# Kernel optimization log

Measured on AMD Instinct MI355X. Metric: run time of the kernel, lower is better.

Reference implementation:

```python
"""Two-layer hybrid bidirectional encoder trunk applied to two request groups with shared weights.

Layer 0: bidirectional Griffin recurrent block (centred width-4 depthwise conv + forward and backward RG-LRU scans).
Layer 1: windowed grouped-query attention (|i-j| <= 128) with a learned per-head sink logit and a T5 relative-position bias.
Every layer: post-norm DeepNorm residual x <- LN(alpha*x + mixer(x)), then x <- LN(alpha*x + SwiGLU(x)).

Inputs:  x_prompt (BATCH, SEQ, D_MODEL), x_sample (DEC_BATCH, DEC_SEQ, D_MODEL), weights.
Outputs: (y_prompt (BATCH, SEQ, D_MODEL), y_sample (DEC_BATCH, DEC_SEQ, D_MODEL)).
"""
import math
import jax, jax.numpy as jnp
from jax import lax
import numpy as np

D_MODEL = 2048
BATCH = 1
SEQ = 8192
DEPTH = 2
DEC_BATCH = 4
DEC_SEQ = 2048

N_MIXERS = 2
N_LRU_LAYERS = (DEPTH + 1) // 2
N_ATTN_LAYERS = DEPTH // 2
D_RNN = D_MODEL
LRU_BLOCKS = 16
LRU_BW = D_RNN // LRU_BLOCKS
CONV_W = 4
LRU_C = 8.0
HEAD_DIM = 128
N_HEADS = D_MODEL // HEAD_DIM
N_KV = 4
GROUP = N_HEADS // N_KV
WINDOW = 128
BLOCK = 128
QKV_DIM = (N_HEADS + 2 * N_KV) * HEAD_DIM
NUM_BUCKETS = 32
MAX_DISTANCE = 128
D_FF = int(math.ceil(8 * D_MODEL / 3 / 256) * 256)
ALPHA = (2 * DEPTH) ** 0.25
BETA = (8 * DEPTH) ** -0.25
LN_EPS = 1e-5
NEG = -1e30


def layer_norm(x, g, b):
    xf = x.astype(jnp.float32)
    mu = xf.mean(-1, keepdims=True)
    var = jnp.mean(jnp.square(xf - mu), -1, keepdims=True)
    y = (xf - mu) * lax.rsqrt(var + LN_EPS)
    return (y * g.astype(jnp.float32) + b.astype(jnp.float32)).astype(x.dtype)


def swiglu(x, w_gu, w_down):
    gu = x @ w_gu
    g, u = gu[..., :D_FF], gu[..., D_FF:]
    return (jax.nn.silu(g) * u) @ w_down


def centred_depthwise_conv(x, w, b):
    S = x.shape[1]
    left = CONV_W // 2
    xp = jnp.pad(x, ((0, 0), (left, CONV_W - 1 - left), (0, 0)))
    y = b
    for k in range(CONV_W):
        y = y + xp[:, k:k + S] * w[k]
    return y


def _lin_combine(c1, c2):
    a1, b1 = c1
    a2, b2 = c2
    return a1 * a2, a2 * b1 + b2


def linear_recurrence(a, b, reverse):
    return lax.associative_scan(_lin_combine, (a, b), reverse=reverse, axis=1)[1]


def rglru_block(x, w_in, conv_w, conv_b, gate_w, gate_b, lam, w_out):
    B, S, _ = x.shape
    proj = x @ w_in
    y_branch = jax.nn.gelu(proj[..., :D_RNN])
    xr = centred_depthwise_conv(proj[..., D_RNN:], conv_w, conv_b)
    xb = xr.reshape(B, S, LRU_BLOCKS, LRU_BW)
    g = jnp.einsum('bsni,egnio->egbsno', xb, gate_w) + gate_b[:, :, None, None]
    g = jax.nn.sigmoid(g.astype(jnp.float32)).reshape(2, 2, B, S, D_RNN)
    r, i = g[:, 0], g[:, 1]
    log_a = -LRU_C * r * jax.nn.softplus(-lam.astype(jnp.float32))[:, None, None, :]
    a = jnp.exp(log_a)
    u = jnp.sqrt(-jnp.expm1(2.0 * log_a)) * i * xr.astype(jnp.float32)[None]
    h = linear_recurrence(a[0], u[0], False) + linear_recurrence(a[1], u[1], True)
    return (y_branch * h.astype(x.dtype)) @ w_out


def t5_bucket(rel):
    nb = NUM_BUCKETS // 2
    ret = (rel > 0).astype(np.int32) * nb
    n = np.abs(rel)
    max_exact = nb // 2
    nn = np.maximum(n, 1).astype(np.float32)
    large = max_exact + (np.log(nn / max_exact) / math.log(MAX_DISTANCE / max_exact) * (nb - max_exact)).astype(np.int32)
    large = np.minimum(large, nb - 1)
    return (ret + np.where(n < max_exact, n, large)).astype(np.int32)


def band_structure(S):
    nblk = S // BLOCK
    q = np.arange(BLOCK)[:, None]
    c = np.arange(3 * BLOCK)[None, :]
    rel = c - BLOCK - q
    band = np.abs(rel) <= WINDOW
    key_abs = (np.arange(nblk)[:, None] - 1) * BLOCK + np.arange(3 * BLOCK)[None, :]
    key_ok = (key_abs >= 0) & (key_abs < S)
    mask = band[None] & key_ok[:, None, :]
    return mask, t5_bucket(rel)


def _key_windows(t, B, nblk):
    tp = jnp.pad(t, ((0, 0), (BLOCK, BLOCK), (0, 0), (0, 0)))
    tb = tp.reshape(B, nblk + 2, BLOCK, N_KV, HEAD_DIM)
    return jnp.concatenate([tb[:, :-2], tb[:, 1:-1], tb[:, 2:]], axis=2)


def windowed_gqa(x, w_qkv, sink, w_out, rel_bias):
    B, S, _ = x.shape
    nblk = S // BLOCK
    mask, bucket = band_structure(S)
    qkv = x @ w_qkv
    q = qkv[..., :N_HEADS * HEAD_DIM].reshape(B, nblk, BLOCK, N_KV, GROUP, HEAD_DIM) * (HEAD_DIM ** -0.5)
    k = qkv[..., N_HEADS * HEAD_DIM:(N_HEADS + N_KV) * HEAD_DIM].reshape(B, S, N_KV, HEAD_DIM)
    v = qkv[..., (N_HEADS + N_KV) * HEAD_DIM:].reshape(B, S, N_KV, HEAD_DIM)
    kw = _key_windows(k, B, nblk)
    vw = _key_windows(v, B, nblk)
    bias = jnp.transpose(rel_bias[bucket], (2, 0, 1)).reshape(N_KV, GROUP, BLOCK, 3 * BLOCK)
    logits = jnp.einsum('bnqkgd,bnckd->bnkgqc', q, kw).astype(jnp.float32) + bias.astype(jnp.float32)
    logits = jnp.where(mask[None, :, None, None], logits, NEG)
    s = sink.reshape(N_KV, GROUP).astype(jnp.float32)[None, None, :, :, None, None]
    m = jnp.maximum(logits.max(-1, keepdims=True), s)
    p = jnp.exp(logits - m)
    p = p / (p.sum(-1, keepdims=True) + jnp.exp(s - m))
    o = jnp.einsum('bnkgqc,bnckd->bnqkgd', p.astype(vw.dtype), vw).reshape(B, S, N_HEADS * HEAD_DIM)
    return o @ w_out


def trunk(x, lru_w_in, lru_conv_w, lru_conv_b, lru_gate_w, lru_gate_b, lru_lambda, lru_w_out,
          attn_w_qkv, attn_sink, attn_w_out, rel_bias, ffn_w_gu, ffn_w_down, ln_g, ln_b):
    for l in range(DEPTH):
        j = l // N_MIXERS
        if l % N_MIXERS == 0:
            h = rglru_block(x, lru_w_in[j], lru_conv_w[j], lru_conv_b[j], lru_gate_w[j],
                            lru_gate_b[j], lru_lambda[j], lru_w_out[j])
        else:
            h = windowed_gqa(x, attn_w_qkv[j], attn_sink[j], attn_w_out[j], rel_bias)
        x = layer_norm(ALPHA * x + h, ln_g[l, 0], ln_b[l, 0])
        x = layer_norm(ALPHA * x + swiglu(x, ffn_w_gu[l], ffn_w_down[l]), ln_g[l, 1], ln_b[l, 1])
    return x


def setup_inputs(seed: int = 0) -> dict:
    key = jax.random.key(seed)
    ks = jax.random.split(key, 20)
    nrm = jax.random.normal
    f32 = jnp.float32
    u = jax.random.uniform(ks[7], (N_LRU_LAYERS, 2, D_RNN), f32, 0.9, 0.999)
    s = u ** (1.0 / LRU_C)
    return {
        'x_prompt': nrm(ks[0], (BATCH, SEQ, D_MODEL), f32),
        'x_sample': nrm(ks[1], (DEC_BATCH, DEC_SEQ, D_MODEL), f32),
        'lru_w_in': nrm(ks[2], (N_LRU_LAYERS, D_MODEL, 2 * D_RNN), f32) * D_MODEL ** -0.5,
        'lru_conv_w': nrm(ks[3], (N_LRU_LAYERS, CONV_W, D_RNN), f32) * CONV_W ** -0.5,
        'lru_conv_b': nrm(ks[4], (N_LRU_LAYERS, D_RNN), f32) * 0.01,
        'lru_gate_w': nrm(ks[5], (N_LRU_LAYERS, 2, 2, LRU_BLOCKS, LRU_BW, LRU_BW), f32) * LRU_BW ** -0.5,
        'lru_gate_b': nrm(ks[6], (N_LRU_LAYERS, 2, 2, LRU_BLOCKS, LRU_BW), f32) * 0.01,
        'lru_lambda': jnp.log(s) - jnp.log1p(-s),
        'lru_w_out': nrm(ks[8], (N_LRU_LAYERS, D_RNN, D_MODEL), f32) * (D_RNN ** -0.5 * BETA),
        'attn_w_qkv': nrm(ks[9], (N_ATTN_LAYERS, D_MODEL, QKV_DIM), f32) * D_MODEL ** -0.5,
        'attn_sink': nrm(ks[10], (N_ATTN_LAYERS, N_HEADS), f32) * 0.5,
        'attn_w_out': nrm(ks[11], (N_ATTN_LAYERS, N_HEADS * HEAD_DIM, D_MODEL), f32) * ((N_HEADS * HEAD_DIM) ** -0.5 * BETA),
        'rel_bias': nrm(ks[12], (NUM_BUCKETS, N_HEADS), f32) * 0.2,
        'ffn_w_gu': nrm(ks[13], (DEPTH, D_MODEL, 2 * D_FF), f32) * D_MODEL ** -0.5,
        'ffn_w_down': nrm(ks[14], (DEPTH, D_FF, D_MODEL), f32) * (D_FF ** -0.5 * BETA),
        'ln_g': 1.0 + 0.02 * nrm(ks[15], (DEPTH, 2, D_MODEL), f32),
        'ln_b': 0.02 * nrm(ks[16], (DEPTH, 2, D_MODEL), f32),
    }


def reference(x_prompt, x_sample, lru_w_in, lru_conv_w, lru_conv_b, lru_gate_w, lru_gate_b, lru_lambda,
              lru_w_out, attn_w_qkv, attn_sink, attn_w_out, rel_bias, ffn_w_gu, ffn_w_down, ln_g, ln_b):
    y_prompt = trunk(x_prompt, lru_w_in, lru_conv_w, lru_conv_b, lru_gate_w, lru_gate_b, lru_lambda, lru_w_out,
                     attn_w_qkv, attn_sink, attn_w_out, rel_bias, ffn_w_gu, ffn_w_down, ln_g, ln_b)
    y_sample = trunk(x_sample, lru_w_in, lru_conv_w, lru_conv_b, lru_gate_w, lru_gate_b, lru_lambda, lru_w_out,
                     attn_w_qkv, attn_sink, attn_w_out, rel_bias, ffn_w_gu, ffn_w_down, ln_g, ln_b)
    return (y_prompt, y_sample)
```

## Files before the change

### kernel.hip

```cpp
#include <hip/hip_runtime.h>
#include <hip/hip_cooperative_groups.h>
#include <cstdio>
namespace cg = cooperative_groups;

#define LAS __attribute__((address_space(3)))
typedef _Float16 h16;
typedef _Float16 f16x8 __attribute__((ext_vector_type(8)));
typedef _Float16 f16x4 __attribute__((ext_vector_type(4)));
typedef _Float16 f16x2 __attribute__((ext_vector_type(2)));
typedef float f32x4 __attribute__((ext_vector_type(4)));
typedef float f32x2 __attribute__((ext_vector_type(2)));
typedef unsigned u32x4 __attribute__((ext_vector_type(4)));
typedef unsigned u32x2 __attribute__((ext_vector_type(2)));

constexpr int NT = 16384, DM = 2048, DFF = 5632, NQKV = 3072;
constexpr float ALPHA = 1.41421356237309515f;
constexpr float LN_EPS = 1e-5f;
constexpr int LDS_STAGE = 131072, LDS_VEC = LDS_STAGE + 16, LDS_BYTES = LDS_VEC + 16384;

constexpr size_t SZ_WIN = (size_t)4096 * 2048 * 2, SZ_WSQ = (size_t)2048 * 2048 * 2, SZ_WGU = (size_t)11264 * 2048 * 2, SZ_WDN = (size_t)2048 * 5632 * 2, SZ_WQKV = (size_t)3072 * 2048 * 2;
constexpr size_t OFF_WIN = 0, OFF_WOUT0 = OFF_WIN + SZ_WIN, OFF_WGU0 = OFF_WOUT0 + SZ_WSQ, OFF_WDN0 = OFF_WGU0 + SZ_WGU, OFF_WQKV = OFF_WDN0 + SZ_WDN,
                 OFF_WAO = OFF_WQKV + SZ_WQKV, OFF_WGU1 = OFF_WAO + SZ_WSQ, OFF_WDN1 = OFF_WGU1 + SZ_WGU, OFF_GT = OFF_WDN1 + SZ_WDN;
constexpr size_t SZ_GT = (size_t)16 * 4 * 128 * 128 * 2, SZ_AGG = (size_t)128 * 2 * 2048 * 4;
constexpr size_t OFF_AGGA = OFF_GT + SZ_GT, OFF_AGGH = OFF_AGGA + SZ_AGG, OFF_CARRY = OFF_AGGH + SZ_AGG, OFF_BAR = OFF_CARRY + SZ_AGG, OFF_STATS = OFF_BAR + 16384, OFF_VEC = OFF_STATS + 524288, OFF_XH = OFF_VEC + 262144;
constexpr size_t ZERO_BYTES = 16384 + 524288 + 262144;
constexpr int VEC_GU0 = 0, VEC_GU1 = 2 * 11264, VEC_QKV = 4 * 11264;
constexpr size_t SZ_ACT = (size_t)NT * DM * 2;
constexpr size_t OFF_R = OFF_XH + SZ_ACT;
constexpr size_t WS_END = OFF_R + 5 * SZ_ACT;

struct Params {
    const float *x_prompt, *x_sample, *lru_w_in, *lru_conv_w, *lru_conv_b, *lru_gate_w, *lru_gate_b, *lru_lambda, *lru_w_out,
                *attn_w_qkv, *attn_sink, *attn_w_out, *rel_bias, *ffn_w_gu, *ffn_w_down, *ln_g, *ln_b;
    float* out; unsigned char* ws;
};

template <class T> __device__ __forceinline__ T* lnd(T* p) { asm volatile("" : "+s"(p)); return p; }
__device__ __forceinline__ int lnd_tid() { int t = threadIdx.x; asm volatile("" : "+v"(t)); return t; }
#define GAS __attribute__((address_space(1)))
__device__ __forceinline__ f32x4 ldg4(const float* p) { return *(const GAS f32x4*)(p); }
__device__ __forceinline__ f32x2 ldg2(const float* p) { return *(const GAS f32x2*)(p); }
__device__ __forceinline__ void stg4(float* p, f32x4 v) { *(GAS f32x4*)p = v; }
__device__ __forceinline__ void stg4h(h16* p, u32x4 v) { *(GAS u32x4*)p = v; }
__device__ __forceinline__ void lds_barrier() { asm volatile("s_waitcnt lgkmcnt(0)\n\ts_barrier" ::: "memory"); }
__device__ __forceinline__ unsigned pk2(float a, float b) { f16x2 v; v.x = (h16)a; v.y = (h16)b; return __builtin_bit_cast(unsigned, v); }
__device__ __forceinline__ float fast_rcp(float x) { return __builtin_amdgcn_rcpf(x); }
__device__ __forceinline__ float sigmoidf_(float x) { return fast_rcp(1.0f + __expf(-x)); }
__device__ __forceinline__ float gelu_tanh(float x) { const float y = 1.5957691216057308f * (x + 0.044715f * x * x * x); return x * fast_rcp(1.0f + __expf(-y)); }
__device__ __forceinline__ float silu_(float x) { return x * fast_rcp(1.0f + __expf(-x)); }
__device__ __forceinline__ void seq_bounds(int t, int& s0, int& s1) { if (t < 8192) { s0 = 0; s1 = 8192; } else { s0 = 8192 + ((t - 8192) >> 11 << 11); s1 = s0 + 2048; } }

namespace pg8 {
constexpr int BM = 256, BK = 64, HALF = 128, HTB = HALF * BK * 2, NXCD = 8, WGM = 8;
__device__ __forceinline__ int lds_byte(int r, int c) { const int st = (r >> 4) * 2 + (c >> 5), rr = r & 15, cc = c & 31, ob = rr * 64 + cc * 2; return st * 1024 + (ob ^ (((ob >> 9) & 1) << 5)); }
__device__ __forceinline__ void stage_rc(int b, int& R, int& C) { const int st = b / 1024, sb = b % 1024, swz = sb ^ (((sb >> 9) & 1) << 5); R = (st >> 1) * 16 + swz / 64; C = (st & 1) * 32 + (swz % 64) / 2; }
__device__ __forceinline__ int perm32(int rho) { const int n = rho >> 4, i = rho & 15; return 8 * (i >> 2) + 4 * n + (i & 3); }
struct Unit { int pm, pn; };
struct Gemm { const h16* A; const h16* Bt; int M, N, K; };
struct StaticOrder {
    int nM, nN, nwg, G, c;
    __device__ void init(int M, int N, int G_, int c_) { nM = M / BM; nN = N / BM; nwg = nM * nN; G = G_; c = c_; }
    __device__ bool next(int i, Unit& u) const {
        const long L = (long)i * G + c; if (L >= nwg) return false;
        int wgid = (int)L; { const int q = nwg / NXCD, r = nwg % NXCD, xcd = wgid % NXCD, off = wgid / NXCD; wgid = (xcd < r ? xcd * (q + 1) : r * (q + 1) + (xcd - r) * q) + off; }
        const int nig = WGM * nN, gid = wgid / nig, fm = gid * WGM, gsz = (nM - fm) < WGM ? (nM - fm) : WGM;
        u.pm = fm + ((wgid % nig) % gsz); u.pn = (wgid % nig) / gsz; return true;
    }
};


__device__ __forceinline__ void row_mu_rstd(const float* stats, int row, float& mu, float& rs) {
    const f32x2 st = ldg2(stats + 2 * (size_t)row); mu = st.x * (1.0f / DM); rs = rsqrtf(fmaxf(st.y * (1.0f / DM) - mu * mu, 0.f) + LN_EPS); }
__device__ __forceinline__ void rows_mu_rstd(const float* stats, int row0, float (&mu)[2][4], float (&rs)[2][4]) {
    f32x2 st[8];
#pragma unroll
    for (int i = 0; i < 8; ++i) st[i] = ldg2(stats + 2 * (size_t)(row0 + (i >> 2) * 128 + (i & 3) * 16));
// ... 361 lines not shown
    conv_matrix<0, false>(p.ffn_w_down + (size_t)5632 * 2048, 5632, 2048, (h16*)(ws + OFF_WDN1), L, nullptr, nullptr, nullptr, nullptr, rot);
    for (int tile = blockIdx.x; tile < 256; tile += gridDim.x) {
        const int mat = tile >> 2, sub = tile & 3, ti = sub >> 1, to = sub & 1;
        const int eg = mat >> 4, n = mat & 15;
        conv_tile<false>(p.lru_gate_w + (size_t)mat * 16384 + (size_t)(ti * 64) * 128 + to * 64, 128,
                  (h16*)(ws + OFF_GT) + (size_t)(n * 4 + eg) * 16384 + (size_t)(to * 64) * 128 + ti * 64, 128, L, nullptr, nullptr, nullptr, nullptr);
    }
    h16* xh = (h16*)(ws + OFF_XH);
    const size_t nchunk = (size_t)NT * DM / 8, half = (size_t)8192 * DM / 8;
    const size_t stride = (size_t)gridDim.x * 512;
    for (size_t i = (size_t)blockIdx.x * 512 + lnd_tid(); i < nchunk; i += 4 * stride) {
        f32x4 a[4], b[4];
#pragma unroll
        for (int q = 0; q < 4; ++q) { const size_t k = i + q * stride; const float* sp = (k < half) ? p.x_prompt + k * 8 : p.x_sample + (k - half) * 8; a[q] = ldg4(sp); b[q] = ldg4(sp + 4); }
#pragma unroll
        for (int q = 0; q < 4; ++q) { const size_t k = i + q * stride;
            u32x4 w; w.x = pk2(a[q].x, a[q].y); w.y = pk2(a[q].z, a[q].w); w.z = pk2(b[q].x, b[q].y); w.w = pk2(b[q].z, b[q].w);
            *(GAS u32x4*)(xh + k * 8) = w; }
    }
}

constexpr int XR_LD = 136;
__device__ __forceinline__ float one_minus_exp2la(float la, float a) {
    const float y = 2.0f * la;
    const float poly = -y * (1.0f + y * (0.5f + y * (1.0f / 6.0f + y * (1.0f / 24.0f + y * (1.0f / 120.0f + y * (1.0f / 720.0f))))));
    return (y > -0.25f) ? poly : (1.0f - a * a);
}
__device__ __forceinline__ f32x4 exp2v(f32x4 x) { f32x4 r; r[0] = __builtin_amdgcn_exp2f(x[0]); r[1] = __builtin_amdgcn_exp2f(x[1]); r[2] = __builtin_amdgcn_exp2f(x[2]); r[3] = __builtin_amdgcn_exp2f(x[3]); return r; }
__device__ __forceinline__ f32x4 rcpv(f32x4 x) { f32x4 r; r[0] = __builtin_amdgcn_rcpf(x[0]); r[1] = __builtin_amdgcn_rcpf(x[1]); r[2] = __builtin_amdgcn_rcpf(x[2]); r[3] = __builtin_amdgcn_rcpf(x[3]); return r; }
__device__ __forceinline__ void gate_au(f32x4 ar, f32x4 ai, float gbr, float gbi, float nsp, f32x4 xv, f32x4& a, f32x4& u) {
    const float L2E = 1.4426950408889634f;
    const f32x4 rg = rcpv(exp2v(ar * (-L2E) + (-L2E * gbr)) + 1.0f), ig = rcpv(exp2v(ai * (-L2E) + (-L2E * gbi)) + 1.0f);
    const f32x4 la = rg * nsp; a = exp2v(la * L2E);
    const f32x4 y = la + la;
    const f32x4 poly = -y * (y * (y * (y * (y * (y * (1.0f / 720.0f) + (1.0f / 120.0f)) + (1.0f / 24.0f)) + (1.0f / 6.0f)) + 0.5f) + 1.0f);
    f32x4 polyp = poly, dir = 1.0f - a * a;
    asm volatile("" : "+v"(polyp), "+v"(dir));
    f32x4 om;
#pragma unroll
    for (int j = 0; j < 4; ++j) om[j] = (y[j] > -0.25f) ? polyp[j] : dir[j];
    f32x4 sq; sq[0] = __builtin_amdgcn_sqrtf(om[0]); sq[1] = __builtin_amdgcn_sqrtf(om[1]); sq[2] = __builtin_amdgcn_sqrtf(om[2]); sq[3] = __builtin_amdgcn_sqrtf(om[3]);
    u = sq * ig * xv;
}
__device__ void lru_local_phase(const Params& p, unsigned char* ldsb) {
    unsigned char* ws = lnd(p.ws);
    const GAS h16* xpre = (const GAS h16*)(ws + OFF_R + SZ_ACT);
    GAS h16* HL = (GAS h16*)(ws + OFF_R + 2 * SZ_ACT); GAS h16* PF = (GAS h16*)(ws + OFF_R + 3 * SZ_ACT); GAS h16* PB = (GAS h16*)(ws + OFF_R + 4 * SZ_ACT);
    GAS float* aggA = (GAS float*)(ws + OFF_AGGA); GAS float* aggH = (GAS float*)(ws + OFF_AGGH);
    const GAS h16* Gt = (const GAS h16*)(ws + OFF_GT);
    h16* xr = (h16*)ldsb;
    const int tid = lnd_tid(), w = tid >> 6, lane = tid & 63, fr = lane & 15, fq = lane >> 4;
    const int nblk = blockIdx.x >> 4, tile0 = (blockIdx.x & 15) * 8;
    const int cl = 16 * w + fr, c = 128 * nblk + cl;
    float gb[4], nsp[2];
#pragma unroll
    for (int eg = 0; eg < 4; ++eg) gb[eg] = ((const GAS float*)p.lru_gate_b)[(eg * 16 + nblk) * 128 + cl];
#pragma unroll
    for (int e = 0; e < 2; ++e) { const float x = -((const GAS float*)p.lru_lambda)[e * 2048 + c]; nsp[e] = -8.0f * (fmaxf(x, 0.f) + log1pf(expf(-fabsf(x)))); }
    const int cg8 = (tid & 15) * 8, tg = tid >> 4;

    f16x8 pre[7];
#define LRU_PRELOAD(tile_) do { const int t0_ = (tile_) * 128; int s0_, s1_; seq_bounds(t0_, s0_, s1_); _Pragma("unroll") for (int i = 0; i < 7; ++i) { \
        const int tr = t0_ + 4 * tg - 2 + i; pre[i] = (f16x8){0, 0, 0, 0, 0, 0, 0, 0}; \
        if (tr >= s0_ && tr < s1_) pre[i] = *(const GAS f16x8*)(xpre + (size_t)tr * DM + 128 * nblk + cg8); } } while (0)
    LRU_PRELOAD(tile0);
    for (int it = 0; it < 8; ++it) {
        const int tile = tile0 + it, t0 = tile * 128;
        {
            float cw[4][8], cb[8];
            { const float* cbp = p.lru_conv_b + 128 * nblk + cg8; const f32x4 b0 = ldg4(cbp), b1 = ldg4(cbp + 4);
#pragma unroll
              for (int j = 0; j < 4; ++j) { cb[j] = b0[j]; cb[4 + j] = b1[j]; }
#pragma unroll
              for (int k = 0; k < 4; ++k) { const float* wp = p.lru_conv_w + k * 2048 + 128 * nblk + cg8; const f32x4 w0 = ldg4(wp), w1 = ldg4(wp + 4);
#pragma unroll
                  for (int j = 0; j < 4; ++j) { cw[k][j] = w0[j]; cw[k][4 + j] = w1[j]; } } }
            float o[4][8];
#pragma unroll
            for (int j = 0; j < 4; ++j)
#pragma unroll
                for (int q = 0; q < 8; ++q) o[j][q] = cb[q];
#pragma unroll
            for (int i = 0; i < 7; ++i) {
                const f16x8 v = pre[i];
#pragma unroll
                for (int j = 0; j < 4; ++j) { const int k = i - j; if (k >= 0 && k < 4) {
#pragma unroll
                        for (int q = 0; q < 8; ++q) o[j][q] += cw[k][q] * (float)v[q]; } }
            }
#pragma unroll
            for (int j = 0; j < 4; ++j) { u32x4 wv; wv.x = pk2(o[j][0], o[j][1]); wv.y = pk2(o[j][2], o[j][3]); wv.z = pk2(o[j][4], o[j][5]); wv.w = pk2(o[j][6], o[j][7]);
                *(u32x4*)(xr + (4 * tg + j) * XR_LD + cg8) = wv; }
        }
        lds_barrier();
        float* hfl = (float*)(ldsb + 128 * XR_LD * 2);
        const size_t tg0 = (size_t)(t0 >> 2);
        {
            float Prun = 1.f, hrun = 0.f;
            f16x8 Bf[2][4];
#pragma unroll
            for (int eg = 0; eg < 2; ++eg)
#pragma unroll
                for (int ks = 0; ks < 4; ++ks) Bf[eg][ks] = *(const GAS f16x8*)(Gt + ((size_t)(nblk * 4 + eg) * 128 + cl) * 128 + 32 * ks + 8 * fq);
#pragma unroll
            for (int m = 0; m < 8; ++m) {
                f32x4 ar = {0.f, 0.f, 0.f, 0.f}, ai = {0.f, 0.f, 0.f, 0.f};
#pragma unroll
                for (int ks = 0; ks < 4; ++ks) { const f16x8 Af = *(const f16x8*)(xr + (16 * m + fr) * XR_LD + 32 * ks + 8 * fq);
                    ar = __builtin_amdgcn_mfma_f32_16x16x32_f16(Af, Bf[0][ks], ar, 0, 0, 0); ai = __builtin_amdgcn_mfma_f32_16x16x32_f16(Af, Bf[1][ks], ai, 0, 0, 0); }
                f32x4 xv, a, u;
#pragma unroll
                for (int r = 0; r < 4; ++r) xv[r] = (float)xr[(16 * m + 4 * fq + r) * XR_LD + cl];
                gate_au(ar, ai, gb[0], gb[1], nsp[0], xv, a, u);
                float A = (a[0] * a[1]) * (a[2] * a[3]); float H = u[0]; H = a[1] * H + u[1]; H = a[2] * H + u[2]; H = a[3] * H + u[3];
                { const float A1 = __shfl(A, (lane - 16) & 63), H1 = __shfl(H, (lane - 16) & 63); if (fq >= 1) { H = A * H1 + H; A = A1 * A; } }
                { const float A2 = __shfl(A, (lane - 32) & 63), H2 = __shfl(H, (lane - 32) & 63); if (fq >= 2) { H = A * H2 + H; A = A2 * A; } }
                float Ae = __shfl(A, (lane - 16) & 63), He = __shfl(H, (lane - 16) & 63); if (fq == 0) { Ae = 1.f; He = 0.f; }
                const float At = __shfl(A, 48 + fr), Ht = __shfl(H, 48 + fr);
                float Pst = Prun * Ae, hst = Ae * hrun + He; f32x4 hv, pv;
#pragma unroll
                for (int r = 0; r < 4; ++r) { hst = a[r] * hst + u[r]; Pst *= a[r]; hv[r] = hst; pv[r] = Pst; }
                *(f32x4*)(hfl + ((m * 4 + fq) * 128 + cl) * 4) = hv;
                { u32x2 w; w.x = pk2(pv[0], pv[1]); w.y = pk2(pv[2], pv[3]); *(GAS u32x2*)(PF + ((tg0 + 4 * m + fq) * DM + c) * 4) = w; }
                hrun = At * hrun + Ht; Prun = Prun * At;
            }
            if (fq == 0) { aggA[(size_t)(tile * 2 + 0) * 2048 + c] = Prun; aggH[(size_t)(tile * 2 + 0) * 2048 + c] = hrun; }
        }
        if (it < 7) LRU_PRELOAD(tile + 1);
        {
            float Prun = 1.f, hrun = 0.f;
            f16x8 Bf[2][4];
#pragma unroll
            for (int eg = 0; eg < 2; ++eg)
#pragma unroll
                for (int ks = 0; ks < 4; ++ks) Bf[eg][ks] = *(const GAS f16x8*)(Gt + ((size_t)(nblk * 4 + 2 + eg) * 128 + cl) * 128 + 32 * ks + 8 * fq);
#pragma unroll
            for (int mm = 0; mm < 8; ++mm) { const int m = 7 - mm;
                f32x4 ar = {0.f, 0.f, 0.f, 0.f}, ai = {0.f, 0.f, 0.f, 0.f};
#pragma unroll
                for (int ks = 0; ks < 4; ++ks) { const f16x8 Af = *(const f16x8*)(xr + (16 * m + fr) * XR_LD + 32 * ks + 8 * fq);
                    ar = __builtin_amdgcn_mfma_f32_16x16x32_f16(Af, Bf[0][ks], ar, 0, 0, 0); ai = __builtin_amdgcn_mfma_f32_16x16x32_f16(Af, Bf[1][ks], ai, 0, 0, 0); }
                f32x4 xv, a, u;
#pragma unroll
                for (int r = 0; r < 4; ++r) xv[r] = (float)xr[(16 * m + 4 * fq + r) * XR_LD + cl];
                gate_au(ar, ai, gb[2], gb[3], nsp[1], xv, a, u);
                float A = (a[0] * a[1]) * (a[2] * a[3]); float H = u[3]; H = a[2] * H + u[2]; H = a[1] * H + u[1]; H = a[0] * H + u[0];
                { const float A1 = __shfl(A, (lane + 16) & 63), H1 = __shfl(H, (lane + 16) & 63); if (fq <= 2) { H = A * H1 + H; A = A1 * A; } }
                { const float A2 = __shfl(A, (lane + 32) & 63), H2 = __shfl(H, (lane + 32) & 63); if (fq <= 1) { H = A * H2 + H; A = A2 * A; } }
                float Ae = __shfl(A, (lane + 16) & 63), He = __shfl(H, (lane + 16) & 63); if (fq == 3) { Ae = 1.f; He = 0.f; }
                const float At = __shfl(A, fr), Ht = __shfl(H, fr);
                float Pst = Prun * Ae, hst = Ae * hrun + He; f32x4 hv, pv;
#pragma unroll
                for (int rr = 0; rr < 4; ++rr) { const int r = 3 - rr; hst = a[r] * hst + u[r]; Pst *= a[r]; hv[r] = hst; pv[r] = Pst; }
                const f32x4 hfv = *(const f32x4*)(hfl + ((m * 4 + fq) * 128 + cl) * 4); const f32x4 hs = hfv + hv;
                const size_t o = ((tg0 + 4 * m + fq) * DM + c) * 4;
                { u32x2 w; w.x = pk2(pv[0], pv[1]); w.y = pk2(pv[2], pv[3]); *(GAS u32x2*)(PB + o) = w; }
                { u32x2 w; w.x = pk2(hs[0], hs[1]); w.y = pk2(hs[2], hs[3]); *(GAS u32x2*)(HL + o) = w; }
                hrun = At * hrun + Ht; Prun = Prun * At;
            }
            if (fq == 0) { aggA[(size_t)(tile * 2 + 1) * 2048 + c] = Prun; aggH[(size_t)(tile * 2 + 1) * 2048 + c] = hrun; }
        }
        lds_barrier();
    }
}
__device__ void lru_carry_phase(const Params& p) {
    unsigned char* ws = lnd(p.ws);
    const GAS float* aggA = (const GAS float*)(ws + OFF_AGGA); const GAS float* aggH = (const GAS float*)(ws + OFF_AGGH); GAS float* carry = (GAS float*)(ws + OFF_CARRY);
    const int gt = blockIdx.x * 512 + lnd_tid();
    if (gt >= 5 * 2 * 2048) return;
    const int seq = gt / 4096, rem = gt % 4096, dir = rem / 2048, c = rem % 2048;
    const int tile0 = seq == 0 ? 0 : 64 + 16 * (seq - 1), ntile = seq == 0 ? 64 : 16;
    float cy = 0.f;
    for (int b = 0; b < ntile; b += 8) {
        float Hh[8], Aa[8]; size_t idx[8];
#pragma unroll
        for (int u = 0; u < 8; ++u) { const int j = dir == 0 ? tile0 + b + u : tile0 + ntile - 1 - b - u; idx[u] = (size_t)(j * 2 + dir) * 2048 + c; Hh[u] = aggH[idx[u]]; Aa[u] = aggA[idx[u]]; }
#pragma unroll
        for (int u = 0; u < 8; ++u) { carry[idx[u]] = cy; cy = Hh[u] + Aa[u] * cy; }
    }
}
__device__ void lru_fixup_phase(const Params& p) {
    unsigned char* ws = lnd(p.ws);
    const GAS h16* YB = (const GAS h16*)(ws + OFF_R); const GAS h16* HL = (const GAS h16*)(ws + OFF_R + 2 * SZ_ACT); const GAS h16* PF = (const GAS h16*)(ws + OFF_R + 3 * SZ_ACT); const GAS h16* PB = (const GAS h16*)(ws + OFF_R + 4 * SZ_ACT);
    const GAS float* carry = (const GAS float*)(ws + OFF_CARRY); GAS h16* out = (GAS h16*)(ws + OFF_XH);
    for (int i = blockIdx.x * 512 + lnd_tid(); i < (NT / 4) * 256; i += gridDim.x * 512) {
        const int tg = i >> 8, c8 = (i & 255) * 8, tile = tg >> 5; const size_t o4 = ((size_t)tg * DM + c8) * 4;
        f16x8 hl[4], pf[4], pb[4], y[4];
#pragma unroll
        for (int q = 0; q < 4; ++q) { hl[q] = *(const GAS f16x8*)(HL + o4 + 8 * q); pf[q] = *(const GAS f16x8*)(PF + o4 + 8 * q); pb[q] = *(const GAS f16x8*)(PB + o4 + 8 * q); y[q] = *(const GAS f16x8*)(YB + (size_t)(4 * tg + q) * DM + c8); }
        const GAS float* cf = carry + (size_t)(tile * 2) * 2048 + c8; const GAS float* cbk = cf + 2048;
        const f32x4 cf0 = *(const GAS f32x4*)cf, cf1 = *(const GAS f32x4*)(cf + 4), cb0 = *(const GAS f32x4*)cbk, cb1 = *(const GAS f32x4*)(cbk + 4);
#pragma unroll
        for (int r = 0; r < 4; ++r) {
            float v[8];
#pragma unroll
            for (int j = 0; j < 8; ++j) { const float cfj = j < 4 ? cf0[j & 3] : cf1[j & 3], cbj = j < 4 ? cb0[j & 3] : cb1[j & 3]; const int e = (j & 1) * 4 + r;
                v[j] = (float)y[r][j] * ((float)hl[j >> 1][e] + (float)pf[j >> 1][e] * cfj + (float)pb[j >> 1][e] * cbj); }
            u32x4 wv; wv.x = pk2(v[0], v[1]); wv.y = pk2(v[2], v[3]); wv.z = pk2(v[4], v[5]); wv.w = pk2(v[6], v[7]);
            *(GAS u32x4*)(out + (size_t)(4 * tg + r) * DM + c8) = wv;
        }
    }
}

__device__ void ln_final_phase(const h16* z0, const float* g0, const float* b0, float* out0) {
    const GAS h16* z = (const GAS h16*)lnd(z0); const float* g = lnd(g0); const float* b = lnd(b0); float* out = lnd(out0);
    const int tidl = lnd_tid(), lane = tidl & 63, gw = blockIdx.x * 8 + (tidl >> 6), nw = gridDim.x * 8;
    for (int row0 = gw; row0 < NT; row0 += 2 * nw) {
        f16x8 hv[2][4];
#pragma unroll
        for (int r = 0; r < 2; ++r)
#pragma unroll
            for (int i = 0; i < 4; ++i) hv[r][i] = *(const GAS f16x8*)(z + (size_t)(row0 + r * nw) * DM + 8 * (lane + 64 * i));
#pragma unroll
        for (int r = 0; r < 2; ++r) {
            const int row = row0 + r * nw; float s = 0.f;
#pragma unroll
            for (int i = 0; i < 4; ++i)
#pragma unroll
                for (int j = 0; j < 8; ++j) s += (float)hv[r][i][j];
#pragma unroll
            for (int o = 32; o >= 1; o >>= 1) s += __shfl_xor(s, o);
            const float mean = s * (1.0f / DM); float q = 0.f;
#pragma unroll
            for (int i = 0; i < 4; ++i)
#pragma unroll
                for (int j = 0; j < 8; ++j) { const float d = (float)hv[r][i][j] - mean; q += d * d; }
#pragma unroll
            for (int o = 32; o >= 1; o >>= 1) q += __shfl_xor(q, o);
            const float rstd = rsqrtf(q * (1.0f / DM) + LN_EPS);
#pragma unroll
            for (int i = 0; i < 4; ++i) { const int col = 8 * (lane + 64 * i);
                const f32x4 g0v = ldg4(g + col), g1v = ldg4(g + col + 4), b0v = ldg4(b + col), b1v = ldg4(b + col + 4);
                f32x4 y0, y1;
#pragma unroll
                for (int j = 0; j < 4; ++j) { y0[j] = ((float)hv[r][i][j] - mean) * rstd * g0v[j] + b0v[j]; y1[j] = ((float)hv[r][i][4 + j] - mean) * rstd * g1v[j] + b1v[j]; }
                stg4(out + (size_t)row * DM + col, y0); stg4(out + (size_t)row * DM + col + 4, y1); }
        }
    }
}
// ... 14 lines not shown
    lds_barrier();
    const float sk = ((const GAS float*)p.attn_sink)[h] * 1.4426950408889634f;
    const int kkey = tid >> 4, kdc = (tid & 15) * 8;
    const int vd = tid >> 3, vkc = (tid & 7) * 8;
    for (int it = 0; it < 4; ++it) {
        const int item = blockIdx.x + 256 * it, qb = item >> 2, t0 = qb * 64; int s0, s1; seq_bounds(t0, s0, s1);
        int qtok[2]; f16x8 Qf[2][4];
#pragma unroll
        for (int qt = 0; qt < 2; ++qt) { qtok[qt] = t0 + 32 * qhalf + 16 * qt + fr;
#pragma unroll
            for (int ks = 0; ks < 4; ++ks) Qf[qt][ks] = *(const GAS f16x8*)(Q + (size_t)qtok[qt] * DM + h * 128 + 32 * ks + 8 * fq); }
        float mrun[2] = {sk, sk}, lrun[2]; lrun[0] = lrun[1] = (fq == 0) ? 1.f : 0.f;
        f32x4 Oa[8][2];
#pragma unroll
        for (int dt = 0; dt < 8; ++dt) { Oa[dt][0] = (f32x4){0.f, 0.f, 0.f, 0.f}; Oa[dt][1] = (f32x4){0.f, 0.f, 0.f, 0.f}; }
        int kt_lo = 0, kt_hi = 4;
        while (t0 - 128 + 64 * kt_lo < s0) ++kt_lo;
        while (t0 - 128 + 64 * kt_hi + 64 > s1) --kt_hi;
        u32x4 pk0, pk1, pv0, pv1;
        { const int kb = t0 - 128 + 64 * kt_lo;
          pk0 = *(const GAS u32x4*)(Kk + (size_t)(kb + kkey) * 512 + kvh * 128 + kdc); pk1 = *(const GAS u32x4*)(Kk + (size_t)(kb + kkey + 32) * 512 + kvh * 128 + kdc);
          pv0 = *(const GAS u32x4*)(VT + (size_t)(kvh * 128 + vd) * NT + kb + vkc); pv1 = *(const GAS u32x4*)(VT + (size_t)(kvh * 128 + vd + 64) * NT + kb + vkc); }
        lds_barrier();
        { h16* Kw = (h16*)ldsb; h16* Vw = Kw + 64 * KS_LD;
          *(u32x4*)(Kw + kkey * KS_LD + kdc) = pk0; *(u32x4*)(Kw + (kkey + 32) * KS_LD + kdc) = pk1;
          *(u32x4*)(Vw + vd * VS_LD + vkc) = pv0; *(u32x4*)(Vw + (vd + 64) * VS_LD + vkc) = pv1; }
        for (int kt = kt_lo; kt <= kt_hi; ++kt) {
            const int kb = t0 - 128 + 64 * kt, cur = (kt - kt_lo) & 1;
            const h16* Ks = (const h16*)(ldsb + cur * KVB); const h16* Vs = Ks + 64 * KS_LD;
            if (kt < kt_hi) { const int kn = kb + 64;
                pk0 = *(const GAS u32x4*)(Kk + (size_t)(kn + kkey) * 512 + kvh * 128 + kdc); pk1 = *(const GAS u32x4*)(Kk + (size_t)(kn + kkey + 32) * 512 + kvh * 128 + kdc);
                pv0 = *(const GAS u32x4*)(VT + (size_t)(kvh * 128 + vd) * NT + kn + vkc); pv1 = *(const GAS u32x4*)(VT + (size_t)(kvh * 128 + vd + 64) * NT + kn + vkc); }
            lds_barrier();
            f32x4 S[4][2];
#pragma unroll
            for (int kp = 0; kp < 4; ++kp)
#pragma unroll
                for (int qt = 0; qt < 2; ++qt) { const float* bp = Bt + g * BT_LD + (kb + 4 * fq - qtok[qt] + 192) + 16 * kp;
                    S[kp][qt] = (f32x4){bp[0], bp[1], bp[2], bp[3]}; }
#pragma unroll
            for (int ks = 0; ks < 4; ++ks)
#pragma unroll
                for (int kp = 0; kp < 4; ++kp) { const f16x8 Kf = *(const f16x8*)(Ks + (16 * kp + fr) * KS_LD + 32 * ks + 8 * fq);
                    S[kp][0] = __builtin_amdgcn_mfma_f32_16x16x32_f16(Kf, Qf[0][ks], S[kp][0], 0, 0, 0);
                    S[kp][1] = __builtin_amdgcn_mfma_f32_16x16x32_f16(Kf, Qf[1][ks], S[kp][1], 0, 0, 0); }
            f16x8 Pf[2][2];
#pragma unroll
            for (int qt = 0; qt < 2; ++qt) {
                float tmax = -3.0e38f;
#pragma unroll
                for (int kp = 0; kp < 4; ++kp)
#pragma unroll
                    for (int r = 0; r < 4; ++r) tmax = fmaxf(tmax, S[kp][qt][r]);
                tmax = fmaxf(tmax, __shfl_xor(tmax, 16)); tmax = fmaxf(tmax, __shfl_xor(tmax, 32));
                if (__builtin_amdgcn_ballot_w64(tmax > mrun[qt] + 8.0f) != 0ull) {
                    const float mnew = fmaxf(mrun[qt], tmax), alpha = __builtin_amdgcn_exp2f(mrun[qt] - mnew); mrun[qt] = mnew; lrun[qt] *= alpha;
#pragma unroll
                    for (int dt = 0; dt < 8; ++dt) Oa[dt][qt] *= alpha;
                }
                const float mref = mrun[qt];
                float ls = 0.f;
#pragma unroll
                for (int kp = 0; kp < 4; ++kp)
#pragma unroll
                    for (int r = 0; r < 4; ++r) { const float pe = __builtin_amdgcn_exp2f(S[kp][qt][r] - mref); S[kp][qt][r] = pe; ls += pe; }
                lrun[qt] += ls;
#pragma unroll
                for (int i = 0; i < 2; ++i) { f16x8 pf;
#pragma unroll
                    for (int j = 0; j < 4; ++j) { pf[j] = (h16)S[2 * i][qt][j]; pf[4 + j] = (h16)S[2 * i + 1][qt][j]; }
                    Pf[i][qt] = pf; }
            }
#pragma unroll
            for (int dt = 0; dt < 8; ++dt)
#pragma unroll
                for (int i = 0; i < 2; ++i) {
                    const f16x4 va = *(const f16x4*)(Vs + (16 * dt + fr) * VS_LD + 32 * i + 4 * fq), vb = *(const f16x4*)(Vs + (16 * dt + fr) * VS_LD + 32 * i + 16 + 4 * fq);
                    const f16x8 Vf = __builtin_shufflevector(va, vb, 0, 1, 2, 3, 4, 5, 6, 7);
                    Oa[dt][0] = __builtin_amdgcn_mfma_f32_16x16x32_f16(Vf, Pf[i][0], Oa[dt][0], 0, 0, 0);
                    Oa[dt][1] = __builtin_amdgcn_mfma_f32_16x16x32_f16(Vf, Pf[i][1], Oa[dt][1], 0, 0, 0); }
            if (kt < kt_hi) { h16* Kw = (h16*)(ldsb + (cur ^ 1) * KVB); h16* Vw = Kw + 64 * KS_LD;
                *(u32x4*)(Kw + kkey * KS_LD + kdc) = pk0; *(u32x4*)(Kw + (kkey + 32) * KS_LD + kdc) = pk1;
                *(u32x4*)(Vw + vd * VS_LD + vkc) = pv0; *(u32x4*)(Vw + (vd + 64) * VS_LD + vkc) = pv1; }
        }
#pragma unroll
        for (int qt = 0; qt < 2; ++qt) { float l = lrun[qt]; l += __shfl_xor(l, 16); l += __shfl_xor(l, 32); const float inv = 1.0f / l;
#pragma unroll
            for (int dt = 0; dt < 8; ++dt) { const f32x4 o = Oa[dt][qt] * inv; u32x2 wv; wv.x = pk2(o[0], o[1]); wv.y = pk2(o[2], o[3]);
                *(GAS u32x2*)(O + (size_t)qtok[qt] * DM + h * 128 + 16 * dt + 4 * fq) = wv; } }
    }
}

#define XB_TMO      128
#define XB_XCNT(j)  (256  + 64 * (j))
#define XB_XSUB(j)  (1280 + 64 * (j))
#define XB_XGEN(j)  (2304 + 64 * (j))
#define XB_TOP      3328
#define XB_TOPGEN   3392
#define XCD_BAR_WORDS 3456
#define XB_SPIN_CAP (1u << 20)
__device__ __forceinline__ unsigned xb_ld(unsigned* p)              { return __hip_atomic_load(p, __ATOMIC_RELAXED, __HIP_MEMORY_SCOPE_AGENT); }
__device__ __forceinline__ unsigned xb_add(unsigned* p, unsigned v) { return __hip_atomic_fetch_add(p, v, __ATOMIC_RELAXED, __HIP_MEMORY_SCOPE_AGENT); }
__device__ __forceinline__ unsigned xb_xcc_id() { return (unsigned)__builtin_amdgcn_s_getreg((3 << 11) | 20) & 0xFu; }
#define XB_SPIN(cond, bar) do { unsigned _sp = 0; while (cond) { __builtin_amdgcn_s_sleep(1); \
    if ((++_sp & 255u) == 0u) { if (xb_ld(&(bar)[XB_TMO])) break; if (_sp > XB_SPIN_CAP) { atomicAdd(&(bar)[XB_TMO], 1u); break; } } } } while (0)
struct XcdBarrier { unsigned* bar; unsigned x; volatile LAS unsigned* st; };
__device__ __forceinline__ XcdBarrier xcd_barrier_post(unsigned* bar, volatile LAS unsigned* st) {
    XcdBarrier b; b.bar = bar; b.x = xb_xcc_id(); b.st = st;
// ... 154 lines not shown
```

Baseline: 3.346 ms.

## Split LRU tiles into four independent 32-step runs and drop shuffle scan

The RG-LRU local phase now remaps the A-operand rows so each lane-quarter owns a contiguous 32-timestep run. The forward and backward scans then become serial per-lane recurrences with no cross-lane shuffle prefix, and one aggregate per run is emitted, which grows the aggregate buffers fourfold. The carry phase scans four times as many segments with a 32-wide unroll, and the fixup maps tiles to the finer run granularity. Smaller tweaks: x values are extracted via an identity-matrix MFMA instead of scalar LDS reads, backward-gate weights are prefetched during the forward loop, and the attention row-max shuffles now run only inside the rare rescale branch.

```diff
diff --git a/kernel.hip b/kernel.hip
--- a/kernel.hip
+++ b/kernel.hip
@@ -21,7 +21,7 @@
 constexpr size_t SZ_WIN = (size_t)4096 * 2048 * 2, SZ_WSQ = (size_t)2048 * 2048 * 2, SZ_WGU = (size_t)11264 * 2048 * 2, SZ_WDN = (size_t)2048 * 5632 * 2, SZ_WQKV = (size_t)3072 * 2048 * 2;
 constexpr size_t OFF_WIN = 0, OFF_WOUT0 = OFF_WIN + SZ_WIN, OFF_WGU0 = OFF_WOUT0 + SZ_WSQ, OFF_WDN0 = OFF_WGU0 + SZ_WGU, OFF_WQKV = OFF_WDN0 + SZ_WDN,
                  OFF_WAO = OFF_WQKV + SZ_WQKV, OFF_WGU1 = OFF_WAO + SZ_WSQ, OFF_WDN1 = OFF_WGU1 + SZ_WGU, OFF_GT = OFF_WDN1 + SZ_WDN;
-constexpr size_t SZ_GT = (size_t)16 * 4 * 128 * 128 * 2, SZ_AGG = (size_t)128 * 2 * 2048 * 4;
+constexpr size_t SZ_GT = (size_t)16 * 4 * 128 * 128 * 2, SZ_AGG = (size_t)512 * 2 * 2048 * 4;
 constexpr size_t OFF_AGGA = OFF_GT + SZ_GT, OFF_AGGH = OFF_AGGA + SZ_AGG, OFF_CARRY = OFF_AGGH + SZ_AGG, OFF_BAR = OFF_CARRY + SZ_AGG, OFF_STATS = OFF_BAR + 16384, OFF_VEC = OFF_STATS + 524288, OFF_XH = OFF_VEC + 262144;
 constexpr size_t ZERO_BYTES = 16384 + 524288 + 262144;
 constexpr int VEC_GU0 = 0, VEC_GU1 = 2 * 11264, VEC_QKV = 4 * 11264;
@@ -489,6 +489,9 @@
     const int tid = lnd_tid(), w = tid >> 6, lane = tid & 63, fr = lane & 15, fq = lane >> 4;
     const int nblk = blockIdx.x >> 4, tile0 = (blockIdx.x & 15) * 8;
     const int cl = 16 * w + fr, c = 128 * nblk + cl;
+    f16x8 Bid;
+#pragma unroll
+    for (int j = 0; j < 8; ++j) Bid[j] = (8 * fq + j == 16 * (w & 1) + fr) ? (h16)1.0f : (h16)0.0f;
     float gb[4], nsp[2];
 #pragma unroll
     for (int eg = 0; eg < 4; ++eg) gb[eg] = ((const GAS float*)p.lru_gate_b)[(eg * 16 + nblk) * 128 + cl];
@@ -532,6 +535,8 @@
         lds_barrier();
         float* hfl = (float*)(ldsb + 128 * XR_LD * 2);
         const size_t tg0 = (size_t)(t0 >> 2);
+        const int arow = 32 * (fr >> 2) + (fr & 3);
+        f16x8 Bb[2][4];
         {
             float Prun = 1.f, hrun = 0.f;
             f16x8 Bf[2][4];
@@ -541,61 +546,48 @@
                 for (int ks = 0; ks < 4; ++ks) Bf[eg][ks] = *(const GAS f16x8*)(Gt + ((size_t)(nblk * 4 + eg) * 128 + cl) * 128 + 32 * ks + 8 * fq);
 #pragma unroll
             for (int m = 0; m < 8; ++m) {
+                if (m == 6) {
+#pragma unroll
+                    for (int eg = 0; eg < 2; ++eg)
+#pragma unroll
+                        for (int ks = 0; ks < 4; ++ks) Bb[eg][ks] = *(const GAS f16x8*)(Gt + ((size_t)(nblk * 4 + 2 + eg) * 128 + cl) * 128 + 32 * ks + 8 * fq);
+                }
                 f32x4 ar = {0.f, 0.f, 0.f, 0.f}, ai = {0.f, 0.f, 0.f, 0.f};
 #pragma unroll
-                for (int ks = 0; ks < 4; ++ks) { const f16x8 Af = *(const f16x8*)(xr + (16 * m + fr) * XR_LD + 32 * ks + 8 * fq);
+                for (int ks = 0; ks < 4; ++ks) { const f16x8 Af = *(const f16x8*)(xr + (arow + 4 * m) * XR_LD + 32 * ks + 8 * fq);
                     ar = __builtin_amdgcn_mfma_f32_16x16x32_f16(Af, Bf[0][ks], ar, 0, 0, 0); ai = __builtin_amdgcn_mfma_f32_16x16x32_f16(Af, Bf[1][ks], ai, 0, 0, 0); }
-                f32x4 xv, a, u;
-#pragma unroll
-                for (int r = 0; r < 4; ++r) xv[r] = (float)xr[(16 * m + 4 * fq + r) * XR_LD + cl];
+                f32x4 a, u;
+                const f32x4 xv = __builtin_amdgcn_mfma_f32_16x16x32_f16(*(const f16x8*)(xr + (arow + 4 * m) * XR_LD + 32 * (w >> 1) + 8 * fq), Bid, (f32x4){0.f, 0.f, 0.f, 0.f}, 0, 0, 0);
                 gate_au(ar, ai, gb[0], gb[1], nsp[0], xv, a, u);
-                float A = (a[0] * a[1]) * (a[2] * a[3]); float H = u[0]; H = a[1] * H + u[1]; H = a[2] * H + u[2]; H = a[3] * H + u[3];
-                { const float A1 = __shfl(A, (lane - 16) & 63), H1 = __shfl(H, (lane - 16) & 63); if (fq >= 1) { H = A * H1 + H; A = A1 * A; } }
-                { const float A2 = __shfl(A, (lane - 32) & 63), H2 = __shfl(H, (lane - 32) & 63); if (fq >= 2) { H = A * H2 + H; A = A2 * A; } }
-                float Ae = __shfl(A, (lane - 16) & 63), He = __shfl(H, (lane - 16) & 63); if (fq == 0) { Ae = 1.f; He = 0.f; }
-                const float At = __shfl(A, 48 + fr), Ht = __shfl(H, 48 + fr);
-                float Pst = Prun * Ae, hst = Ae * hrun + He; f32x4 hv, pv;
-#pragma unroll
-                for (int r = 0; r < 4; ++r) { hst = a[r] * hst + u[r]; Pst *= a[r]; hv[r] = hst; pv[r] = Pst; }
+                f32x4 hv, pv;
+#pragma unroll
+                for (int r = 0; r < 4; ++r) { hrun = a[r] * hrun + u[r]; Prun *= a[r]; hv[r] = hrun; pv[r] = Prun; }
                 *(f32x4*)(hfl + ((m * 4 + fq) * 128 + cl) * 4) = hv;
-                { u32x2 w; w.x = pk2(pv[0], pv[1]); w.y = pk2(pv[2], pv[3]); *(GAS u32x2*)(PF + ((tg0 + 4 * m + fq) * DM + c) * 4) = w; }
-                hrun = At * hrun + Ht; Prun = Prun * At;
+                { u32x2 w; w.x = pk2(pv[0], pv[1]); w.y = pk2(pv[2], pv[3]); *(GAS u32x2*)(PF + ((tg0 + 8 * fq + m) * DM + c) * 4) = w; }
             }
-            if (fq == 0) { aggA[(size_t)(tile * 2 + 0) * 2048 + c] = Prun; aggH[(size_t)(tile * 2 + 0) * 2048 + c] = hrun; }
+            aggA[(size_t)((tile * 4 + fq) * 2 + 0) * 2048 + c] = Prun; aggH[(size_t)((tile * 4 + fq) * 2 + 0) * 2048 + c] = hrun;
         }
         if (it < 7) LRU_PRELOAD(tile + 1);
         {
             float Prun = 1.f, hrun = 0.f;
-            f16x8 Bf[2][4];
-#pragma unroll
-            for (int eg = 0; eg < 2; ++eg)
-#pragma unroll
-                for (int ks = 0; ks < 4; ++ks) Bf[eg][ks] = *(const GAS f16x8*)(Gt + ((size_t)(nblk * 4 + 2 + eg) * 128 + cl) * 128 + 32 * ks + 8 * fq);
 #pragma unroll
             for (int mm = 0; mm < 8; ++mm) { const int m = 7 - mm;
                 f32x4 ar = {0.f, 0.f, 0.f, 0.f}, ai = {0.f, 0.f, 0.f, 0.f};
 #pragma unroll
-                for (int ks = 0; ks < 4; ++ks) { const f16x8 Af = *(const f16x8*)(xr + (16 * m + fr) * XR_LD + 32 * ks + 8 * fq);
-                    ar = __builtin_amdgcn_mfma_f32_16x16x32_f16(Af, Bf[0][ks], ar, 0, 0, 0); ai = __builtin_amdgcn_mfma_f32_16x16x32_f16(Af, Bf[1][ks], ai, 0, 0, 0); }
-                f32x4 xv, a, u;
-#pragma unroll
-                for (int r = 0; r < 4; ++r) xv[r] = (float)xr[(16 * m + 4 * fq + r) * XR_LD + cl];
+                for (int ks = 0; ks < 4; ++ks) { const f16x8 Af = *(const f16x8*)(xr + (arow + 4 * m) * XR_LD + 32 * ks + 8 * fq);
+                    ar = __builtin_amdgcn_mfma_f32_16x16x32_f16(Af, Bb[0][ks], ar, 0, 0, 0); ai = __builtin_amdgcn_mfma_f32_16x16x32_f16(Af, Bb[1][ks], ai, 0, 0, 0); }
+                f32x4 a, u;
+                const f32x4 xv = __builtin_amdgcn_mfma_f32_16x16x32_f16(*(const f16x8*)(xr + (arow + 4 * m) * XR_LD + 32 * (w >> 1) + 8 * fq), Bid, (f32x4){0.f, 0.f, 0.f, 0.f}, 0, 0, 0);
                 gate_au(ar, ai, gb[2], gb[3], nsp[1], xv, a, u);
-                float A = (a[0] * a[1]) * (a[2] * a[3]); float H = u[3]; H = a[2] * H + u[2]; H = a[1] * H + u[1]; H = a[0] * H + u[0];
-                { const float A1 = __shfl(A, (lane + 16) & 63), H1 = __shfl(H, (lane + 16) & 63); if (fq <= 2) { H = A * H1 + H; A = A1 * A; } }
-                { const float A2 = __shfl(A, (lane + 32) & 63), H2 = __shfl(H, (lane + 32) & 63); if (fq <= 1) { H = A * H2 + H; A = A2 * A; } }
-                float Ae = __shfl(A, (lane + 16) & 63), He = __shfl(H, (lane + 16) & 63); if (fq == 3) { Ae = 1.f; He = 0.f; }
-                const float At = __shfl(A, fr), Ht = __shfl(H, fr);
-                float Pst = Prun * Ae, hst = Ae * hrun + He; f32x4 hv, pv;
-#pragma unroll
-                for (int rr = 0; rr < 4; ++rr) { const int r = 3 - rr; hst = a[r] * hst + u[r]; Pst *= a[r]; hv[r] = hst; pv[r] = Pst; }
+                f32x4 hv, pv;
+#pragma unroll
+                for (int rr = 0; rr < 4; ++rr) { const int r = 3 - rr; hrun = a[r] * hrun + u[r]; Prun *= a[r]; hv[r] = hrun; pv[r] = Prun; }
                 const f32x4 hfv = *(const f32x4*)(hfl + ((m * 4 + fq) * 128 + cl) * 4); const f32x4 hs = hfv + hv;
-                const size_t o = ((tg0 + 4 * m + fq) * DM + c) * 4;
+                const size_t o = ((tg0 + 8 * fq + m) * DM + c) * 4;
                 { u32x2 w; w.x = pk2(pv[0], pv[1]); w.y = pk2(pv[2], pv[3]); *(GAS u32x2*)(PB + o) = w; }
                 { u32x2 w; w.x = pk2(hs[0], hs[1]); w.y = pk2(hs[2], hs[3]); *(GAS u32x2*)(HL + o) = w; }
-                hrun = At * hrun + Ht; Prun = Prun * At;
             }
-            if (fq == 0) { aggA[(size_t)(tile * 2 + 1) * 2048 + c] = Prun; aggH[(size_t)(tile * 2 + 1) * 2048 + c] = hrun; }
+            aggA[(size_t)((tile * 4 + fq) * 2 + 1) * 2048 + c] = Prun; aggH[(size_t)((tile * 4 + fq) * 2 + 1) * 2048 + c] = hrun;
         }
         lds_barrier();
     }
@@ -606,14 +598,14 @@
     const int gt = blockIdx.x * 512 + lnd_tid();
     if (gt >= 5 * 2 * 2048) return;
     const int seq = gt / 4096, rem = gt % 4096, dir = rem / 2048, c = rem % 2048;
-    const int tile0 = seq == 0 ? 0 : 64 + 16 * (seq - 1), ntile = seq == 0 ? 64 : 16;
+    const int run0 = (seq == 0 ? 0 : 64 + 16 * (seq - 1)) * 4, nrun = (seq == 0 ? 64 : 16) * 4;
     float cy = 0.f;
-    for (int b = 0; b < ntile; b += 8) {
-        float Hh[8], Aa[8]; size_t idx[8];
-#pragma unroll
-        for (int u = 0; u < 8; ++u) { const int j = dir == 0 ? tile0 + b + u : tile0 + ntile - 1 - b - u; idx[u] = (size_t)(j * 2 + dir) * 2048 + c; Hh[u] = aggH[idx[u]]; Aa[u] = aggA[idx[u]]; }
-#pragma unroll
-        for (int u = 0; u < 8; ++u) { carry[idx[u]] = cy; cy = Hh[u] + Aa[u] * cy; }
+    for (int b = 0; b < nrun; b += 32) {
+        float Hh[32], Aa[32];
+#pragma unroll
+        for (int u = 0; u < 32; ++u) { const int j = dir == 0 ? run0 + b + u : run0 + nrun - 1 - b - u; const size_t i = (size_t)(j * 2 + dir) * 2048 + c; Hh[u] = aggH[i]; Aa[u] = aggA[i]; }
+#pragma unroll
+        for (int u = 0; u < 32; ++u) { const int j = dir == 0 ? run0 + b + u : run0 + nrun - 1 - b - u; carry[(size_t)(j * 2 + dir) * 2048 + c] = cy; cy = Hh[u] + Aa[u] * cy; }
     }
 }
 __device__ void lru_fixup_phase(const Params& p) {
@@ -621,7 +613,7 @@
     const GAS h16* YB = (const GAS h16*)(ws + OFF_R); const GAS h16* HL = (const GAS h16*)(ws + OFF_R + 2 * SZ_ACT); const GAS h16* PF = (const GAS h16*)(ws + OFF_R + 3 * SZ_ACT); const GAS h16* PB = (const GAS h16*)(ws + OFF_R + 4 * SZ_ACT);
     const GAS float* carry = (const GAS float*)(ws + OFF_CARRY); GAS h16* out = (GAS h16*)(ws + OFF_XH);
     for (int i = blockIdx.x * 512 + lnd_tid(); i < (NT / 4) * 256; i += gridDim.x * 512) {
-        const int tg = i >> 8, c8 = (i & 255) * 8, tile = tg >> 5; const size_t o4 = ((size_t)tg * DM + c8) * 4;
+        const int tg = i >> 8, c8 = (i & 255) * 8, tile = tg >> 3; const size_t o4 = ((size_t)tg * DM + c8) * 4;
         f16x8 hl[4], pf[4], pb[4], y[4];
 #pragma unroll
         for (int q = 0; q < 4; ++q) { hl[q] = *(const GAS f16x8*)(HL + o4 + 8 * q); pf[q] = *(const GAS f16x8*)(PF + o4 + 8 * q); pb[q] = *(const GAS f16x8*)(PB + o4 + 8 * q); y[q] = *(const GAS f16x8*)(YB + (size_t)(4 * tg + q) * DM + c8); }
@@ -742,8 +734,8 @@
                 for (int kp = 0; kp < 4; ++kp)
 #pragma unroll
                     for (int r = 0; r < 4; ++r) tmax = fmaxf(tmax, S[kp][qt][r]);
-                tmax = fmaxf(tmax, __shfl_xor(tmax, 16)); tmax = fmaxf(tmax, __shfl_xor(tmax, 32));
                 if (__builtin_amdgcn_ballot_w64(tmax > mrun[qt] + 8.0f) != 0ull) {
+                    tmax = fmaxf(tmax, __shfl_xor(tmax, 16)); tmax = fmaxf(tmax, __shfl_xor(tmax, 32));
                     const float mnew = fmaxf(mrun[qt], tmax), alpha = __builtin_amdgcn_exp2f(mrun[qt] - mnew); mrun[qt] = mnew; lrun[qt] *= alpha;
 #pragma unroll
                     for (int dt = 0; dt < 8; ++dt) Oa[dt][qt] *= alpha;
```

After: 3.305 ms. About the same (-1.2%).
